# Kernel optimization log

Measured on AMD Instinct MI355X. Metric: run time of the kernel, lower is better.

Reference implementation:

```python
import math
import jax
import jax.numpy as jnp
from jax import lax
import numpy as np


D_MODEL = 2048
BATCH = 2
SEQ = 4096
DEPTH = 4

GRID_W = 64
CTX_LEN = 256
N_EVEN = (DEPTH + 1) // 2
N_ODD = DEPTH // 2
EPS = 1e-6

GLA_HEADS = 4
GLA_DK = 128
GLA_DV = 256
GLA_GATE_RANK = 16
GLA_TAU = 16.0
GLA_CHUNK = 64
SC_WIDTH = 1024
DA_HEADS = 8
DA_DQK = 64
DA_DV = 128
ROPE_BASE = 10000.0
ROPE_PAIRS = DA_DQK // 4
Q_BLOCK = 128
ML_HEADS = 4
ML_DK = 128
ML_DV = 256
ML_CHUNK = 64
D_FF = 5632

EVEN_SIZES = (GLA_HEADS * GLA_DK, GLA_HEADS * GLA_DK, GLA_HEADS * GLA_DV, GLA_HEADS * GLA_DV,
              2 * GLA_GATE_RANK, SC_WIDTH, SC_WIDTH, SC_WIDTH)
ODD_SIZES = (DA_HEADS * 2 * DA_DQK, DA_HEADS * 2 * DA_DQK, DA_HEADS * DA_DV,
             ML_HEADS * ML_DK, ML_HEADS * ML_DK, ML_HEADS * ML_DV, ML_HEADS * ML_DV, 4 * ML_HEADS)
EVEN_IN = sum(EVEN_SIZES)
ODD_IN = sum(ODD_SIZES)
EVEN_MIX = GLA_HEADS * GLA_DV + SC_WIDTH
ODD_MIX = DA_HEADS * DA_DV + ML_HEADS * ML_DV


def _rmsnorm(x, g):
    xf = x.astype(jnp.float32)
    y = xf * lax.rsqrt(jnp.mean(xf * xf, axis=-1, keepdims=True) + EPS)
    return (y * g.astype(jnp.float32)).astype(x.dtype)


def _dwconv3(x, w):
    xp = jnp.pad(x, ((0, 0), (1, 1), (0, 0)))
    return xp[:, :-2] * w[0] + xp[:, 1:-1] * w[1] + xp[:, 2:] * w[2]


def _split(a, sizes):
    idx = [int(i) for i in np.cumsum(sizes)[:-1]]
    return jnp.split(a, idx, axis=-1)


def _to_heads(a, h):
    b, n, _ = a.shape
    return a.reshape(b, n, h, -1).transpose(0, 2, 1, 3)


def _from_heads(a):
    b, h, n, d = a.shape
    return a.transpose(0, 2, 1, 3).reshape(b, n, h * d)


def _to_chunks(a, size):
    n = a.shape[2]
    a = a.reshape(a.shape[:2] + (n // size, size) + a.shape[3:])
    return jnp.moveaxis(a, 2, 0).astype(jnp.float32)


def _from_chunks(o):
    o = jnp.moveaxis(o, 0, 2)
    return o.reshape(o.shape[:2] + (-1, o.shape[-1]))


def _gla_scan(q, k, v, g, s0):
    L = GLA_CHUNK
    mask = jnp.tril(jnp.ones((L, L), dtype=bool))[:, :, None]

    def step(S, inp):
        qc, kc, vc, gc = inp
        b = jnp.cumsum(gc, axis=2)
        o_inter = jnp.einsum('bhld,bhde->bhle', qc * jnp.exp(b), S)
        rel = jnp.where(mask, b[:, :, :, None, :] - b[:, :, None, :, :], -jnp.inf)
        A = jnp.einsum('bhijd,bhjd->bhij', qc[:, :, :, None, :] * jnp.exp(rel), kc)
        o_intra = jnp.einsum('bhij,bhje->bhie', A, vc)
        b_last = b[:, :, -1:, :]
        S_new = jnp.exp(b_last[:, :, 0, :])[..., None] * S + jnp.einsum(
            'bhld,bhle->bhde', kc * jnp.exp(b_last - b), vc)
        return S_new, o_inter + o_intra

    S, o = lax.scan(step, s0, tuple(_to_chunks(a, L) for a in (q, k, v, g)))
    return _from_chunks(o), S


def _mlstm_scan(q, k, v, ig, fg, state):
    L = ML_CHUNK
    mask = jnp.tril(jnp.ones((L, L), dtype=bool))

    def step(carry, inp):
        C, n, m = carry
        qc, kc, vc, ic, fc = inp
        b = jnp.cumsum(jax.nn.log_sigmoid(fc), axis=-1)
        a = b + m[..., None]
        dmat = jnp.where(mask, b[..., :, None] - b[..., None, :] + ic[..., None, :], -jnp.inf)
        m_t = jnp.maximum(a, jnp.max(dmat, axis=-1))
        w_inter = jnp.exp(a - m_t)
        s = jnp.einsum('bhtd,bhsd->bhts', qc, kc) * jnp.exp(dmat - m_t[..., None])
        num = w_inter[..., None] * jnp.einsum('bhtd,bhde->bhte', qc, C) + jnp.einsum('bhts,bhse->bhte', s, vc)
        den = w_inter * jnp.einsum('bhtd,bhd->bht', qc, n) + jnp.sum(s, axis=-1)
        h = num / jnp.maximum(jnp.abs(den), jnp.exp(-m_t))[..., None]
        b_last = b[..., -1]
        g_s = b_last[..., None] - b + ic
        m_new = jnp.maximum(b_last + m, jnp.max(g_s, axis=-1))
        carry_decay = jnp.exp(b_last + m - m_new)
        w_s = jnp.exp(g_s - m_new[..., None])
        C_new = carry_decay[..., None, None] * C + jnp.einsum('bhs,bhsd,bhse->bhde', w_s, kc, vc)
        n_new = carry_decay[..., None] * n + jnp.einsum('bhs,bhsd->bhd', w_s, kc)
        return (C_new, n_new, m_new), h

    state, h = lax.scan(step, state, tuple(_to_chunks(a, L) for a in (q, k, v, ig, fg)))
    return _from_chunks(h), state


def _bidir_prefix_scan(scan_fn, init, ctx_fwd, lat_fwd, ctx_bwd, lat_bwd):
    flip = lambda t: tuple(jnp.flip(a, axis=2) for a in t)
    oc_f, st_f = scan_fn(*ctx_fwd, init)
    ol_f, _ = scan_fn(*lat_fwd, st_f)
    oc_b, st_b = scan_fn(*flip(ctx_bwd), init)
    ol_b, _ = scan_fn(*flip(lat_bwd), st_b)
    return oc_f + jnp.flip(oc_b, axis=2), ol_f + jnp.flip(ol_b, axis=2)


def _axial_rope_tables(n_lat):
    rows = n_lat // GRID_W
    row = jnp.repeat(jnp.arange(rows, dtype=jnp.float32), GRID_W)
    col = jnp.tile(jnp.arange(GRID_W, dtype=jnp.float32), rows)
    inv = jnp.power(ROPE_BASE, -jnp.arange(ROPE_PAIRS, dtype=jnp.float32) / ROPE_PAIRS)
    ang_r = row[:, None] * inv
    ang_c = col[:, None] * inv
    return (jnp.cos(ang_r), jnp.sin(ang_r), jnp.cos(ang_c), jnp.sin(ang_c))


def _rope_half(x, cos, sin):
    x1, x2 = jnp.split(x, 2, axis=-1)
    return jnp.concatenate([x1 * cos - x2 * sin, x1 * sin + x2 * cos], axis=-1)


def _axial_rope(x, tabs):
    cr, sr, cc, sc = (t[None, :, None, None, :] for t in tabs)
    xr, xc = jnp.split(x, 2, axis=-1)
    return jnp.concatenate([_rope_half(xr, cr, sr), _rope_half(xc, cc, sc)], axis=-1).astype(x.dtype)


def _diff_softmax(q, k, v, lam):
    s = jnp.einsum('bqhmd,bkhmd->bhmqk', q, k).astype(jnp.float32) * (DA_DQK ** -0.5)
    p = jax.nn.softmax(s, axis=-1)
    w = p[:, :, 0] - lam * p[:, :, 1]
    return jnp.einsum('bhqk,bkhe->bqhe', w.astype(v.dtype), v)


def _even_mixer(hc, hl, w_in, w_out, gate_w2, gate_b, gla_norm_g, sc_conv_w):
    def project(h):
        q, k, v, r, glr, sx, sb, scg = _split(h @ w_in, EVEN_SIZES)
        glr_f, glr_b = jnp.split(glr, 2, axis=-1)
        g_f = jax.nn.log_sigmoid(glr_f @ gate_w2[0] + gate_b[0]) / GLA_TAU
        g_b = jax.nn.log_sigmoid(glr_b @ gate_w2[1] + gate_b[1]) / GLA_TAU
        qkv = (_to_heads(q, GLA_HEADS) * (GLA_DK ** -0.5), _to_heads(k, GLA_HEADS), _to_heads(v, GLA_HEADS))
        conv_out = sb * _dwconv3(scg * sx, sc_conv_w)
        return qkv + (_to_heads(g_f, GLA_HEADS),), qkv + (_to_heads(g_b, GLA_HEADS),), r, conv_out

    fc, bc, rc, cc = project(hc)
    fl, bl, rl, cl = project(hl)
    bsz = hl.shape[0]
    init = jnp.zeros((bsz, GLA_HEADS, GLA_DK, GLA_DV), jnp.float32)
    oc, ol = _bidir_prefix_scan(_gla_scan, init, fc, fl, bc, bl)

    def finish(o, r, conv_out):
        o = _from_heads(_rmsnorm(o.astype(r.dtype), gla_norm_g)) * jax.nn.silu(r)
        return jnp.concatenate([o, conv_out], axis=-1) @ w_out

    return finish(oc, rc, cc), finish(ol, rl, cl)


def _odd_mixer(hc, hl, rope_tabs, layer, w_in, w_out, qn_g, kn_g, lam_p, subln_g,
               ml_conv_w, ml_gate_b, ml_norm_g):
    lam_init = 0.8 - 0.6 * math.exp(-0.3 * layer)
    lam = (jnp.exp(jnp.sum(lam_p[0] * lam_p[1]).astype(jnp.float32))
           - jnp.exp(jnp.sum(lam_p[2] * lam_p[3]).astype(jnp.float32)) + lam_init)

    def project(h, tabs):
        bsz, n, _ = h.shape
        dq, dk, dv, mq, mk, mv, mo, mg = _split(h @ w_in, ODD_SIZES)
        q = _rmsnorm(dq.reshape(bsz, n, DA_HEADS, 2, DA_DQK), qn_g)
        k = _rmsnorm(dk.reshape(bsz, n, DA_HEADS, 2, DA_DQK), kn_g)
        if tabs is not None:
            q = _axial_rope(q, tabs)
            k = _axial_rope(k, tabs)
        v = dv.reshape(bsz, n, DA_HEADS, DA_DV)
        mqk = jax.nn.silu(_dwconv3(jnp.concatenate([mq, mk], axis=-1), ml_conv_w))
        mq, mk = jnp.split(mqk, 2, axis=-1)
        gates = (mg + ml_gate_b).reshape(bsz, n, 2, 2, ML_HEADS)
        gates = jnp.moveaxis(gates, 1, -1).astype(jnp.float32)
        hq, hk, hv = _to_heads(mq, ML_HEADS), _to_heads(mk, ML_HEADS) * (ML_DK ** -0.5), _to_heads(mv, ML_HEADS)
        fwd = (hq, hk, hv, gates[:, 0, 0], gates[:, 0, 1])
        bwd = (hq, hk, hv, gates[:, 1, 0], gates[:, 1, 1])
        return (q, k, v), fwd, bwd, mo

    (qc, kc, vc), fc, bc, moc = project(hc, None)
    (ql, kl, vl), fl, bl, mol = project(hl, rope_tabs)

    da_c = _diff_softmax(qc, kc, vc, lam)
    bsz, n_lat = ql.shape[:2]
    k_all = jnp.concatenate([kc, kl], axis=1)
    v_all = jnp.concatenate([vc, vl], axis=1)
    qb = jnp.moveaxis(ql.reshape((bsz, n_lat // Q_BLOCK, Q_BLOCK) + ql.shape[2:]), 1, 0)
    da_l = lax.map(lambda qq: _diff_softmax(qq, k_all, v_all, lam), qb)
    da_l = jnp.moveaxis(da_l, 0, 1).reshape(bsz, n_lat, DA_HEADS, DA_DV)

    init = (jnp.zeros((bsz, ML_HEADS, ML_DK, ML_DV), jnp.float32),
            jnp.zeros((bsz, ML_HEADS, ML_DK), jnp.float32),
            jnp.zeros((bsz, ML_HEADS), jnp.float32))
    mc, ml = _bidir_prefix_scan(_mlstm_scan, init, fc, fl, bc, bl)

    def finish(da, m, mo):
        b_, n_ = da.shape[:2]
        da = (_rmsnorm(da, subln_g) * (1.0 - lam_init)).reshape(b_, n_, DA_HEADS * DA_DV)
        m = _from_heads(_rmsnorm(m.astype(mo.dtype), ml_norm_g)) * jax.nn.sigmoid(mo)
        return jnp.concatenate([da, m], axis=-1) @ w_out

    return finish(da_c, mc, moc), finish(da_l, ml, mol)


def _conv_ffn(h, w_up, conv_w, conv_b, w_down):
    gate, val = jnp.split(h @ w_up, 2, axis=-1)
    return (jax.nn.silu(_dwconv3(gate, conv_w) + conv_b) * val) @ w_down


def setup_inputs(seed: int = 0) -> dict:
    key = jax.random.key(seed)
    ks = iter(jax.random.split(key, 40))
    f32 = jnp.float32
    D = D_MODEL
    nrm = lambda shape, scale: scale * jax.random.normal(next(ks), shape, f32)
    gain = lambda shape: 1.0 + 0.02 * jax.random.normal(next(ks), shape, f32)
    ib = 0.1 * jax.random.normal(next(ks), (N_ODD, 2, 1, ML_HEADS), f32)
    fb = jax.random.uniform(next(ks), (N_ODD, 2, 1, ML_HEADS), f32, 3.0, 6.0)
    return {
        'x': nrm((BATCH, SEQ, D), 1.0),
        'c': nrm((BATCH, D), 1.0),
        'ctx': nrm((BATCH, CTX_LEN, D), 1.0),
# ... rest of the reference not shown
```

## Files before the change

### kernel.hip

```cpp
#include <hip/hip_runtime.h>
#include <cstdio>
#include <cstdint>
namespace pg8 {
#define PG8_LAS __attribute__((address_space(3)))
typedef unsigned short bf16_t;
typedef short bf16x8 __attribute__((ext_vector_type(8)));
typedef float f32x4 __attribute__((ext_vector_type(4)));
typedef unsigned u32x4 __attribute__((ext_vector_type(4)));
constexpr int BM = 256, BK = 64, HALF = 128, HTB = HALF * BK * 2  , STAGE_BYTES = 8 * HTB, NXCD = 8, WGM = 8;

__host__ __device__ __forceinline__ int lds_byte(int r, int c) { const int st = (r >> 4) * 2 + (c >> 5), rr = r & 15, cc = c & 31, ob = rr * 64 + cc * 2; return st * 1024 + (ob ^ (((ob >> 9) & 1) << 5)); }
__host__ __device__ __forceinline__ void stage_rc(int b, int& R, int& C) { const int st = b / 1024, sb = b % 1024, swz = sb ^ (((sb >> 9) & 1) << 5); R = (st >> 1) * 16 + swz / 64; C = (st & 1) * 32 + (swz % 64) / 2; }
__host__ __device__ __forceinline__ int perm32(int rho) { const int n = rho >> 4, i = rho & 15; return 8 * (i >> 2) + 4 * n + (i & 3); }

struct Unit { int pm, pn; };
struct Gemm { const bf16_t* A; const bf16_t* Bt; int M, N, K; };

struct StaticOrder {
    int nM, nN, nwg, G, c;
    __host__ __device__ void init(int M, int N, int G_, int c_) { nM = M / BM; nN = N / BM; nwg = nM * nN; G = G_; c = c_; }
    __host__ __device__ bool next(int i, Unit& u) const {
        const long L = (long)i * G + c; if (L >= nwg) return false;
        int wgid = (int)L; { const int q = nwg / NXCD, r = nwg % NXCD, xcd = wgid % NXCD, off = wgid / NXCD; wgid = (xcd < r ? xcd * (q + 1) : r * (q + 1) + (xcd - r) * q) + off; }
        const int nig = WGM * nN, gid = wgid / nig, fm = gid * WGM, gsz = (nM - fm) < WGM ? (nM - fm) : WGM;
        u.pm = fm + ((wgid % nig) % gsz); u.pn = (wgid % nig) / gsz; return true;
    }
    __device__ __forceinline__ void a_ready(const Unit&) const {}
    __device__ __forceinline__ void done(const Unit&) const {}
};
__device__ __forceinline__ unsigned cvt_pk_bf16(float lo, float hi) { unsigned r; asm volatile("v_cvt_pk_bf16_f32 %0, %1, %2" : "=v"(r) : "v"(lo), "v"(hi)); return r; }

struct EpiStore {
    static constexpr bool PERM = true, AFTER_DRAIN = false;
    bf16_t* O; int ldc;
    __device__ __forceinline__ void operator()(const f32x4 (&acc)[2][2][4][2], const Unit& u, int wr, int wc, int fr, int fq) const {
        const int row0 = u.pm * BM + wr * 64 + fr, col0 = u.pn * BM + wc * 32 + 8 * fq;
#pragma unroll
        for (int ai = 0; ai < 2; ++ai)
#pragma unroll
            for (int m = 0; m < 4; ++m) { bf16_t* rowp = O + (size_t)(row0 + ai * HALF + m * 16) * ldc + col0;
#pragma unroll
                for (int bj = 0; bj < 2; ++bj) { const f32x4 v0 = acc[ai][bj][m][0], v1 = acc[ai][bj][m][1];
                    u32x4 w; w.x = cvt_pk_bf16(v0[0], v0[1]); w.y = cvt_pk_bf16(v0[2], v0[3]); w.z = cvt_pk_bf16(v1[0], v1[1]); w.w = cvt_pk_bf16(v1[2], v1[3]);
                    *(u32x4*)(rowp + bj * HALF) = w; } }
    }
};
struct EpiResid {
    static constexpr bool PERM = false, AFTER_DRAIN = false;
    float* X; const float* gate; float* out; int final_;
    __device__ __forceinline__ void operator()(const f32x4 (&acc)[2][2][4][2], const Unit& u, int wr, int wc, int fr, int fq) const {
        if (final_ && u.pm >= 32) return;
        const int mi = u.pm < 32 ? (u.pm >> 4) : 2;
        const float* g = gate + (size_t)mi * 12288;
        const int row0 = u.pm * BM + wr * 64 + fr, col0 = u.pn * BM + wc * 32 + 4 * fq;
        f32x4 gv[2][2];
#pragma unroll
        for (int bj = 0; bj < 2; ++bj)
#pragma unroll
            for (int n = 0; n < 2; ++n) gv[bj][n] = *(const f32x4*)(g + col0 + bj * HALF + n * 16);
#pragma unroll
        for (int ai = 0; ai < 2; ++ai)
#pragma unroll
            for (int m = 0; m < 4; ++m) { const size_t ro = (size_t)(row0 + ai * HALF + m * 16) * 2048 + col0; const float* xr = X + ro; float* orow = (final_ ? out : X) + ro;
#pragma unroll
                for (int bj = 0; bj < 2; ++bj)
#pragma unroll
                    for (int n = 0; n < 2; ++n) { const f32x4 xv = *(const f32x4*)(xr + bj * HALF + n * 16); *(f32x4*)(orow + bj * HALF + n * 16) = xv + gv[bj][n] * acc[ai][bj][m][n]; } }
    }
};
template <class Epi, class Sched, bool ALIGN_EPI = false, bool SP2 = false>
__device__ __forceinline__ void gemm_phase(PG8_LAS unsigned char* lds, const Gemm g, const Sched& S, const Epi& E) {
    int tid = threadIdx.x; asm volatile("" : "+v"(tid));
    const int wid = __builtin_amdgcn_readfirstlane(tid >> 6), lane = tid & 63, wr = wid >> 2, wc = wid & 3, fr = lane & 15, fq = lane >> 4;
    const int K = g.K, nt = K / BK;
    unsigned voffA[2], voffB[2];
#pragma unroll
    for (int i = 0; i < 2; ++i) { int R, C; stage_rc(tid * 16 + i * 8192, R, C); const int Rb = Epi::PERM ? ((R & ~31) + perm32(R & 31)) : R;
        voffA[i] = (unsigned)(R * K + C) * 2u; voffB[i] = (unsigned)(Rb * K + C) * 2u; }
    const size_t kstep = (size_t)(BK * 2);
    const size_t hstep = (size_t)HALF * K * 2;
    const size_t tstep = 2 * hstep;
    const unsigned ldsw = (unsigned)wid * 1024u;
    const int aoff = lds_byte(wr * 64 + fr, fq * 8), boff = lds_byte(wc * 32 + fr, fq * 8);
#define PG8_SA(b, h) (((b) * 2 + (h)) * HTB)
#define PG8_SB(b, h) ((4 + (b) * 2 + (h)) * HTB)
#define PG8_STAGE(bufoff, gbase, voff) do { _Pragma("unroll") for (int _i = 0; _i < 2; ++_i) \
        __builtin_amdgcn_global_load_lds((const unsigned*)((const char*)(gbase) + (voff)[_i]), (PG8_LAS unsigned*)(lds + (bufoff) + ldsw + _i * 8192), 16, 0, 0); } while (0)
#define PG8_LDA(dst, b, h) do { _Pragma("unroll") for (int m = 0; m < 4; ++m) _Pragma("unroll") for (int k = 0; k < 2; ++k) dst[m][k] = *(const PG8_LAS bf16x8*)(lds + PG8_SA(b, h) + aoff + m * 2048 + k * 1024); } while (0)
#define PG8_LDB(dst, b, h) do { _Pragma("unroll") for (int n = 0; n < 2; ++n) _Pragma("unroll") for (int k = 0; k < 2; ++k) dst[n][k] = *(const PG8_LAS bf16x8*)(lds + PG8_SB(b, h) + boff + n * 2048 + k * 1024); } while (0)
#define PG8_MMA(ai, bj, At, Bt) do { __builtin_amdgcn_s_setprio(1); _Pragma("unroll") for (int m = 0; m < 4; ++m) _Pragma("unroll") for (int n = 0; n < 2; ++n) _Pragma("unroll") for (int k = 0; k < 2; ++k) \
        acc[ai][bj][m][n] = __builtin_amdgcn_mfma_f32_16x16x32_bf16(Bt[n][k], At[m][k], acc[ai][bj][m][n], 0, 0, 0); __builtin_amdgcn_s_setprio(0); } while (0)
#define PG8_WAIT_V(n) asm volatile("s_waitcnt vmcnt(" #n ")" ::: "memory")
#define PG8_WAIT_L(n) asm volatile("s_waitcnt lgkmcnt(" #n ")" ::: "memory")
#define PG8_BAR __builtin_amdgcn_s_barrier()
#define PG8_SCHED __builtin_amdgcn_sched_barrier(0)
    Unit cur, nxt; int ui = 0;
    if (!S.next(0, cur)) return;
    f32x4 acc[2][2][4][2];
#pragma unroll
    for (int a = 0; a < 2; ++a)
#pragma unroll
        for (int b = 0; b < 2; ++b)
#pragma unroll
            for (int m = 0; m < 4; ++m)
#pragma unroll
                for (int n = 0; n < 2; ++n) acc[a][b][m][n] = (f32x4){0.f, 0.f, 0.f, 0.f};
    bf16x8 At[4][2], B0[2][2], B1[2][2];
    const char* cA = (const char*)g.A + (size_t)cur.pm * tstep; const char* cB = (const char*)g.Bt + (size_t)cur.pn * tstep;
    S.a_ready(cur);
    if constexpr (SP2) {
        PG8_STAGE(PG8_SB(0, 0), cB, voffB); PG8_STAGE(PG8_SB(0, 1), cB + hstep, voffB); PG8_STAGE(PG8_SA(0, 0), cA, voffA); PG8_STAGE(PG8_SA(0, 1), cA + hstep, voffA);
        if (wr == 1) PG8_BAR;
// ... 185 lines not shown
__device__ __forceinline__ void unpack8(const v4u w, float (&f)[8]) { f[0] = bf_lo(w.x); f[1] = bf_hi(w.x); f[2] = bf_lo(w.y); f[3] = bf_hi(w.y); f[4] = bf_lo(w.z); f[5] = bf_hi(w.z); f[6] = bf_lo(w.w); f[7] = bf_hi(w.w); }
__device__ __forceinline__ v4u pack8(const float (&f)[8]) { v4u w; w.x = pk2(f[0], f[1]); w.y = pk2(f[2], f[3]); w.z = pk2(f[4], f[5]); w.w = pk2(f[6], f[7]); return w; }
__device__ __forceinline__ float silu_f(float x) { return x / (1.f + __expf(-x)); }
__device__ __forceinline__ float sigmoid_f(float x) { return 1.f / (1.f + __expf(-x)); }
__device__ __forceinline__ float logsig_f(float z) { return fminf(z, 0.f) - log1pf(__expf(-fabsf(z))); }
__device__ __forceinline__ float wave_sum(float v) {
#pragma unroll
    for (int o = 1; o < 64; o <<= 1) v += __shfl_xor(v, o);
    return v;
}
__device__ __forceinline__ float wave_max(float v) {
#pragma unroll
    for (int o = 1; o < 64; o <<= 1) v = fmaxf(v, __shfl_xor(v, o));
    return v;
}
__device__ __forceinline__ float wave_scan_sum(float v, int dir, int lane) {
#pragma unroll
    for (int o = 1; o < 64; o <<= 1) { const float up = __shfl_up(v, o), dn = __shfl_down(v, o); if (dir == 0) { if (lane >= o) v += up; } else { if (lane + o < 64) v += dn; } }
    return v;
}
__device__ __forceinline__ float wave_scan_max(float v, int dir, int lane) {
#pragma unroll
    for (int o = 1; o < 64; o <<= 1) { const float up = __shfl_up(v, o), dn = __shfl_down(v, o); if (dir == 0) { if (lane >= o) v = fmaxf(v, up); } else { if (lane + o < 64) v = fmaxf(v, dn); } }
    return v;
}
__device__ __forceinline__ bool seq_start(int r) { return r < NLATR ? (r & 4095) == 0 : ((r - NLATR) & 255) == 0; }

__device__ __forceinline__ bf16x8 frag_row(LAS const unsigned char* base, int stride, int row0, int k0, int lane) {
    return *(LAS const bf16x8*)(base + (row0 + (lane & 31)) * stride + (k0 + 8 * (lane >> 5)) * 2);
}
__device__ __forceinline__ s16x4 tr4(LAS const unsigned char* p) { return __builtin_amdgcn_ds_read_tr16_b64_v4i16((LAS s16x4*)p); }
__device__ __forceinline__ bf16x8 frag_tr(LAS const unsigned char* base, int stride, int k0, int col0, int lane) {
    const int h = lane >> 5, blk = (lane >> 4) & 1, q = (lane & 15) >> 2, p = lane & 3;
    LAS const unsigned char* a = base + (k0 + 8 * h + q) * stride + (col0 + 16 * blk + 4 * p) * 2;
    const s16x4 lo = tr4(a), hi = tr4(a + 4 * stride);
    return (bf16x8){lo[0], lo[1], lo[2], lo[3], hi[0], hi[1], hi[2], hi[3]};
}
__device__ __forceinline__ bf16x8 frag_tr_perm(LAS const unsigned char* base, int stride, int k0, int col0, int lane) {
    const int h = lane >> 5, blk = (lane >> 4) & 1, q = (lane & 15) >> 2, p = lane & 3;
    LAS const unsigned char* a = base + (k0 + 4 * h + q) * stride + (col0 + 16 * blk + 4 * p) * 2;
    const s16x4 lo = tr4(a), hi = tr4(a + 8 * stride);
    return (bf16x8){lo[0], lo[1], lo[2], lo[3], hi[0], hi[1], hi[2], hi[3]};
}
#define MFMA32(a, b, c) __builtin_amdgcn_mfma_f32_32x32x16_bf16((a), (b), (c), 0, 0, 0)
__device__ __forceinline__ f32x16 zero16() { f32x16 z;
#pragma unroll
    for (int i = 0; i < 16; ++i) z[i] = 0.f;
    return z; }
__device__ __forceinline__ void load_tile(LAS unsigned char* dst, int ls, const bf16* src, size_t ld, int rows, int cols, int tid) {
    const int cpr = cols >> 3, n = rows * cpr;
    for (int c = tid; c < n; c += NTHR) { const int r = c / cpr, cc = c - r * cpr; *(LAS v4u*)(dst + r * ls + cc * 16) = *(const v4u*)(src + (size_t)r * ld + cc * 8); }
}

__device__ __forceinline__ void transpose_item(const float* W, int K, int N, int Npad, bf16* WT, LAS float* scr, int item, int lane) {
    const int nblk = Npad / 32, kb = item / nblk, nb = item - kb * nblk, k0 = 64 * kb, n0 = 32 * nb;
    const int n = n0 + (lane & 31);
#pragma unroll 8
    for (int i = 0; i < 32; ++i) { const int kk = 2 * i + (lane >> 5); scr[kk * 33 + (lane & 31)] = n < N ? W[(size_t)(k0 + kk) * N + n] : 0.f; }
    asm volatile("s_waitcnt lgkmcnt(0)" ::: "memory");
    const int c = lane & 7;
#pragma unroll
    for (int j = 0; j < 4; ++j) { const int nn = (lane >> 3) + 8 * j; const LAS float* s = scr + (8 * c) * 33 + nn;
        v4u o; o.x = pk2(s[0 * 33], s[1 * 33]); o.y = pk2(s[2 * 33], s[3 * 33]); o.z = pk2(s[4 * 33], s[5 * 33]); o.w = pk2(s[6 * 33], s[7 * 33]);
        *(v4u*)(WT + (size_t)(n0 + nn) * K + k0 + 8 * c) = o; }
    asm volatile("s_waitcnt lgkmcnt(0)" ::: "memory");
}
__device__ __forceinline__ void tr_matrix(const float* W, int K, int N, int Npad, bf16* WT, LAS float* scr, int& off, int gw, int NGW, int lane) {
    const int nitems = (K / 64) * (Npad / 32);
    int start = (gw - off) % NGW; if (start < 0) start += NGW;
    for (int it = start; it < nitems; it += NGW) transpose_item(W, K, N, Npad, WT, scr, it, lane);
    off = (off + nitems) % NGW;
}
__device__ __forceinline__ void ph_prologue(const Args& a, unsigned char* ws, LAS unsigned char* lds, int tid, int lane, int wave, int bid, int G) {
    float* MOD = (float*)(ws + WS_MOD);
    LAS float* vec = (LAS float*)(lds + 73728);
    LAS float* red = (LAS float*)(lds + 98304);
    for (int e = tid; e < 3 * DM; e += NTHR) { const float v = e < 2 * DM ? a.in[1][e] : a.in[3][e - 2 * DM]; vec[e] = silu_f(v); }
    __syncthreads();
    for (int it = bid; it < 4 * 48; it += G) {
        const int layer = it / 48, cg = it - layer * 48, col = cg * 256 + 4 * lane;
        const float* W = a.in[4] + (size_t)layer * DM * 12288 + col;
        f32x4 a0 = {0.f, 0.f, 0.f, 0.f}, a1 = a0, a2 = a0;
#pragma unroll 8
        for (int k = 0; k < 256; ++k) { const int kk = 256 * wave + k; const f32x4 w4 = *(const f32x4*)(W + (size_t)kk * 12288);
            a0 += w4 * vec[kk]; a1 += w4 * vec[DM + kk]; a2 += w4 * vec[2 * DM + kk]; }
        *(LAS f32x4*)(red + (wave * 3 + 0) * 256 + 4 * lane) = a0; *(LAS f32x4*)(red + (wave * 3 + 1) * 256 + 4 * lane) = a1; *(LAS f32x4*)(red + (wave * 3 + 2) * 256 + 4 * lane) = a2;
        __syncthreads();
        for (int e = tid; e < 768; e += NTHR) { const int j = e >> 8, c = e & 255; float s = a.in[5][layer * 12288 + cg * 256 + c];
#pragma unroll
            for (int w = 0; w < 8; ++w) s += red[(w * 3 + j) * 256 + c];
            MOD[(size_t)(layer * 3 + j) * 12288 + cg * 256 + c] = s; }
        __syncthreads();
    }
    if (bid == G - 1) { float* rope = (float*)(ws + WS_ROPE);
        for (int e = tid; e < 1024; e += NTHR) { const int pos = e >> 4, f = e & 15; const float inv = powf(10000.f, -(float)f / 16.f), ang = (float)pos * inv; rope[e] = cosf(ang); rope[1024 + e] = sinf(ang); } }
    { f32x4* XS = (f32x4*)(ws + WS_XS); const f32x4* x4 = (const f32x4*)a.in[0]; const f32x4* c4 = (const f32x4*)a.in[2];
      const int nl = NLATR * DM / 4, nt = MR * DM / 4;
      for (int e = bid * NTHR + tid; e < nt; e += G * NTHR) XS[e] = e < nl ? x4[e] : c4[e - nl]; }
    LAS float* scr = (LAS float*)(lds + wave * 8448);
    const int gw = bid * NWAVES + wave, NGW = G * NWAVES; int off = 0;
    for (int layer = 0; layer < 4; ++layer) {
        const int li = layer >> 1; unsigned char* wb = ws + WS_W + (size_t)layer * W_LAYER;
        if (layer & 1) tr_matrix(a.in[14] + (size_t)li * DM * ODIN, DM, ODIN, NINP, (bf16*)wb, scr, off, gw, NGW, lane);
        else           tr_matrix(a.in[8] + (size_t)li * DM * EVIN, DM, EVIN, NINP, (bf16*)wb, scr, off, gw, NGW, lane);
        tr_matrix((layer & 1 ? a.in[15] : a.in[9]) + (size_t)li * DM * DM, DM, DM, DM, (bf16*)(wb + W_OUT), scr, off, gw, NGW, lane);
        tr_matrix(a.in[23] + (size_t)layer * DM * NUP, DM, NUP, NUP, (bf16*)(wb + W_UP), scr, off, gw, NGW, lane);
        tr_matrix(a.in[26] + (size_t)layer * DFF * DM, DFF, DM, DM, (bf16*)(wb + W_DN), scr, off, gw, NGW, lane);
    }
}

__device__ __forceinline__ void ph_norm(const float* XS, const float* ng, const float* msh, const float* msc, bf16* H, int gw, int NGW, int lane) {
    for (int row = gw; row < MR; row += NGW) {
        const int mi = row < NLATR ? (row >> 12) : 2;
        const f32x4* xr = (const f32x4*)(XS + (size_t)row * DM) + lane;
        f32x4 v[8]; float ss = 0.f;
#pragma unroll
        for (int j = 0; j < 8; ++j) { v[j] = xr[64 * j]; ss += (v[j].x * v[j].x + v[j].y * v[j].y) + (v[j].z * v[j].z + v[j].w * v[j].w); }
        const float r = rsqrtf(wave_sum(ss) * (1.f / DM) + EPS);
#pragma unroll
        for (int j = 0; j < 8; ++j) { const int col = 4 * lane + 256 * j;
            const f32x4 g4 = *(const f32x4*)(ng + col), sc4 = *(const f32x4*)(msc + (size_t)mi * 12288 + col), sh4 = *(const f32x4*)(msh + (size_t)mi * 12288 + col);
            const f32x4 y = v[j] * r * g4 * (sc4 + 1.f) + sh4;
            v2u o; o.x = pk2(y.x, y.y); o.y = pk2(y.z, y.w);
            *(v2u*)(H + (size_t)row * DM + col) = o; }
    }
}

template <int MODE>
__device__ __forceinline__ void ph_conv(const bf16* SRC, const float* cw, const float* cb, bf16* DST, int gtid, int NT) {
    constexpr int NC = MODE == 0 ? DFF : 1024, NCG = NC / 8, NRB = MR / 16;
    constexpr int LDS_ = MODE == 0 ? NUP : NINP, LDD = MODE == 0 ? DFF : (MODE == 1 ? DM : 1024);
    for (int it = gtid; it < NRB * NCG; it += NT) {
        const int rb = it / NCG, cg = it - rb * NCG, r0 = rb * 16, c0 = cg * 8;
        float w0[8], w1[8], w2[8], bb[8];
#pragma unroll
        for (int j = 0; j < 8; ++j) { w0[j] = cw[c0 + j]; w1[j] = cw[NC + c0 + j]; w2[j] = cw[2 * NC + c0 + j]; bb[j] = MODE == 0 ? cb[c0 + j] : 0.f; }
        auto ld = [&](int r, float (&f)[8]) {
            if (MODE == 0) { unpack8(*(const v4u*)(SRC + (size_t)r * LDS_ + c0), f); }
            else if (MODE == 1) { float s1[8], s2[8]; unpack8(*(const v4u*)(SRC + (size_t)r * LDS_ + 3104 + c0), s1); unpack8(*(const v4u*)(SRC + (size_t)r * LDS_ + 5152 + c0), s2);
#pragma unroll
                for (int j = 0; j < 8; ++j) f[j] = s1[j] * s2[j]; }
            else { unpack8(*(const v4u*)(SRC + (size_t)r * LDS_ + 3072 + c0), f); }
        };
        float prev[8], cur[8], nxt[8];
        if (!seq_start(r0)) ld(r0 - 1, prev); else {
#pragma unroll
            for (int j = 0; j < 8; ++j) prev[j] = 0.f; }
        ld(r0, cur);
#pragma unroll 2
        for (int i = 0; i < 16; ++i) {
            const int r = r0 + i;
            if (i < 15 || !seq_start(r0 + 16)) ld(r + 1, nxt); else {
#pragma unroll
                for (int j = 0; j < 8; ++j) nxt[j] = 0.f; }
            float o[8];
            if (MODE == 0) { float vv[8]; unpack8(*(const v4u*)(SRC + (size_t)r * LDS_ + DFF + c0), vv);
#pragma unroll
                for (int j = 0; j < 8; ++j) o[j] = silu_f(w0[j] * prev[j] + w1[j] * cur[j] + w2[j] * nxt[j] + bb[j]) * vv[j]; }
            else if (MODE == 1) { float vv[8]; unpack8(*(const v4u*)(SRC + (size_t)r * LDS_ + 4128 + c0), vv);
#pragma unroll
// ... 286 lines not shown
            *(LAS v4u*)(Vt + c0r * 272 + c0c * 16) = vr0; *(LAS v4u*)(Vt + (32 + c0r) * 272 + c0c * 16) = vr1; };
        gload(0); lstore(0);
        __syncthreads();
        for (int kt = 0; kt < nkt; ++kt) {
            const bool more = kt + 1 < nkt;
            if (more) gload(kt + 1);
            LAS const unsigned char* Kt = lds + (kt & 1) * 17408; LAS const unsigned char* Vt = lds + 34816 + (kt & 1) * 17408;
#pragma unroll
            for (int kb = 0; kb < 2; ++kb) {
                f32x16 S = zero16();
#pragma unroll
                for (int ks = 0; ks < 4; ++ks) { const bf16x8 a0 = frag_row(Kt, 272, 32 * kb, 64 * mp + 16 * ks, lane); S = MFMA32(a0, Qf[ks], S); }
                unsigned pf[8]; float lacc = 0.f;
#pragma unroll
                for (int i = 0; i < 8; ++i) { const float e0 = __builtin_amdgcn_exp2f(S[2 * i] + negm2), e1 = __builtin_amdgcn_exp2f(S[2 * i + 1] + negm2); lacc += e0 + e1; pf[i] = pk2(e0, e1); }
                ls += lacc;
                const bf16x8 P0 = __builtin_bit_cast(bf16x8, (v4u){pf[0], pf[1], pf[2], pf[3]}), P1 = __builtin_bit_cast(bf16x8, (v4u){pf[4], pf[5], pf[6], pf[7]});
#pragma unroll
                for (int dt = 0; dt < 4; ++dt) { const bf16x8 av0 = frag_tr_perm(Vt, 272, 32 * kb, 32 * dt, lane), av1 = frag_tr_perm(Vt, 272, 32 * kb + 16, 32 * dt, lane);
                    O[dt] = MFMA32(av0, P0, O[dt]); O[dt] = MFMA32(av1, P1, O[dt]); }
            }
            if (more) lstore((kt + 1) & 1);
            __syncthreads();
        }
        const float l = ls + __shfl_xor(ls, 32);
        if (mp == 1) { const float sc = lam / l;
#pragma unroll
            for (int dt = 0; dt < 4; ++dt)
#pragma unroll
                for (int i = 0; i < 16; ++i) Ex[(32 * wq + r) * 132 + 32 * dt + (i & 3) + 8 * (i >> 2) + 4 * h] = O[dt][i] * sc; }
        __syncthreads();
        if (mp == 0) { const float a0 = 1.f / l; float ss = 0.f;
#pragma unroll
            for (int dt = 0; dt < 4; ++dt)
#pragma unroll
                for (int i = 0; i < 16; ++i) { const float v = O[dt][i] * a0 - Ex[(32 * wq + r) * 132 + 32 * dt + (i & 3) + 8 * (i >> 2) + 4 * h]; O[dt][i] = v; ss += v * v; }
            ss += __shfl_xor(ss, 32);
            const float rn = rsqrtf(ss * (1.f / 128.f) + EPS) * (1.f - p.lam_init);
            bf16* dst = p.MIX + (size_t)qrow * DM + hd * 128;
#pragma unroll
            for (int dt = 0; dt < 4; ++dt)
#pragma unroll
                for (int g4 = 0; g4 < 4; ++g4) { const int dv0 = 32 * dt + 8 * g4 + 4 * h; const f32x4 sg = *(const f32x4*)(p.subg + dv0);
                    v2u o; o.x = pk2(O[dt][4 * g4] * rn * sg.x, O[dt][4 * g4 + 1] * rn * sg.y); o.y = pk2(O[dt][4 * g4 + 2] * rn * sg.z, O[dt][4 * g4 + 3] * rn * sg.w);
                    *(v2u*)(dst + dv0) = o; } }
        __syncthreads();
    }
}

#ifndef PHASE_MASK
#define PHASE_MASK 0xFFFFFFu
#endif
#define PM(j) ((PHASE_MASK >> (j)) & 1u)
#define PHASE_BEGIN int tid = tid0, lane = lane0; asm volatile("" : "+v"(tid), "+v"(lane)); int wave = wave0, bid = bid0, G = G0; asm volatile("" : "+s"(wave), "+s"(bid), "+s"(G)); \
    unsigned char* ws = ws0; asm volatile("" : "+s"(ws)); const int gw = bid * NWAVES + wave, NGW = G * NWAVES, gtid = bid * NTHR + tid, NT = G * NTHR; (void)gw; (void)NGW; (void)gtid; (void)NT; (void)lane;
__device__ __forceinline__ void fill_scanp(ScanP& sp, const Args& a, unsigned char* ws, int li, bool even) {
    sp.P = (const bf16*)(ws + WS_P); sp.MQK = (const bf16*)(ws + WS_MQK); sp.MIX = (bf16*)(ws + WS_MIX);
    sp.gw2 = a.in[10] + (size_t)li * 2 * 16 * 512; sp.gb = a.in[11] + (size_t)li * 2 * 512; sp.mgb = a.in[21] + (size_t)li * 16;
    sp.ng = even ? a.in[12] + (size_t)li * 256 : a.in[22] + (size_t)li * 256;
    sp.DSTp = (float*)(ws + WS_DST); sp.SSTp = (bf16*)(ws + WS_SST); sp.GAM = (float*)(ws + WS_SM + SM_GAM); sp.DN = (float*)(ws + WS_SM + SM_DN); sp.NIN = (float*)(ws + WS_SM + SM_NIN);
    sp.BL = (float*)(ws + WS_SM + SM_BL); sp.ML = (float*)(ws + WS_SM + SM_ML); sp.MINp = (float*)(ws + WS_SM + SM_MIN);
}
__global__ void __launch_bounds__(NTHR, 2) fwd_kernel(Args a) {
    extern __shared__ __attribute__((aligned(16))) unsigned char lds_raw[];
    LAS unsigned char* lds = (LAS unsigned char*)lds_raw;
    const int tid0 = threadIdx.x, lane0 = tid0 & 63, wave0 = __builtin_amdgcn_readfirstlane(tid0 >> 6), bid0 = blockIdx.x, G0 = gridDim.x;
    unsigned char* ws0 = a.ws;
    volatile LAS unsigned* MISC = (volatile LAS unsigned*)(lds + MISC_OFF);
    if (tid0 < 32) MISC[tid0] = 0u;
    __syncthreads();
    XcdBarrier bar = xcd_barrier_post((unsigned*)(ws0 + WS_CTL) + CW_BAR + a.li * XCD_BAR_WORDS, MISC + 8);
    const int lo = a.ph_lo, hi = a.ph_hi;
#define IN(k) (lo <= (k) && (k) < hi)
#define SEAM(k) do { if (IN(k) && IN((k) + 1)) xcd_barrier(bar); } while (0)

    if (PM(11) && IN(0)) { PHASE_BEGIN; ph_prologue(a, ws, lds, tid, lane, wave, bid, G); }
    SEAM(0);
    for (int layer = 0; layer < NLAYERS; ++layer) {
        const int pb = 1 + layer * PPL, li = layer >> 1; const bool even = (layer & 1) == 0;
        const size_t mod_off = WS_MOD + (size_t)layer * 3 * 12288 * 4;
        const size_t wb_off = WS_W + (size_t)layer * W_LAYER;

        if (PM(0) && IN(pb + 0)) { PHASE_BEGIN; const float* mod = (const float*)(ws + mod_off);
            ph_norm((const float*)(ws + WS_XS), a.in[6] + (size_t)layer * DM, mod + 0 * DM, mod + 1 * DM, (bf16*)(ws + WS_H), gw, NGW, lane); }
        SEAM(pb + 0);
        if (PM(1) && IN(pb + 1)) { PHASE_BEGIN; pg8::Gemm g{(const bf16*)(ws + WS_H), (const bf16*)(ws + wb_off), MR, NINP, DM}; pg8::StaticOrder S; S.init(MR, NINP, G, bid); pg8::EpiStore E{(bf16*)(ws + WS_P), NINP};
            pg8::gemm_phase<pg8::EpiStore, pg8::StaticOrder, true, true>(lds, g, S, E); }
        SEAM(pb + 1);
        if (PM(2) && IN(pb + 2)) {
            if (even) {
                if (PM(12)) { PHASE_BEGIN; ph_conv<1>((const bf16*)(ws + WS_P), a.in[13] + (size_t)li * 3 * 1024, nullptr, (bf16*)(ws + WS_MIX), gtid, NT); }
                if (PM(13)) { PHASE_BEGIN; ScanP sp; fill_scanp(sp, a, ws, li, even); ph_scan_local<0>(sp, lds, tid, lane, wave, bid, G); }
            } else {
                if (PM(14)) { PHASE_BEGIN; ph_qkprep((const bf16*)(ws + WS_P), a.in[16] + (size_t)li * 64, a.in[17] + (size_t)li * 64, (const float*)(ws + WS_ROPE), (bf16*)(ws + WS_QR), (bf16*)(ws + WS_KR), gw, NGW, lane); }
                if (PM(15)) { PHASE_BEGIN; ph_conv<2>((const bf16*)(ws + WS_P), a.in[20] + (size_t)li * 3 * 1024, nullptr, (bf16*)(ws + WS_MQK), gtid, NT); }
            }
        }
        SEAM(pb + 2);
        if (PM(3) && IN(pb + 3)) { if (!even) { PHASE_BEGIN; ScanP sp; fill_scanp(sp, a, ws, li, even); ph_scan_local<1>(sp, lds, tid, lane, wave, bid, G); } }
        SEAM(pb + 3);
        if (PM(4) && IN(pb + 4)) { PHASE_BEGIN; ScanP sp; fill_scanp(sp, a, ws, li, even); if (even) ph_scan_carry<0>(sp, gtid, NT); else ph_scan_carry<1>(sp, gtid, NT); }
        SEAM(pb + 4);
        if (PM(5) && IN(pb + 5)) {
            if (even) { if (PM(16)) { PHASE_BEGIN; ScanP sp; fill_scanp(sp, a, ws, li, even); ph_scan_out<0>(sp, lds, tid, lane, wave, bid, G); } }
            else {
                if (PM(17)) { PHASE_BEGIN; AttnP ap{(const bf16*)(ws + WS_QR), (const bf16*)(ws + WS_KR), (const bf16*)(ws + WS_P), (bf16*)(ws + WS_MIX), a.in[18] + (size_t)li * 256, a.in[19] + (size_t)li * 128, a.in[16] + (size_t)li * 64, a.in[17] + (size_t)li * 64, 0.8f - 0.6f * expf(-0.3f * (float)layer)};
                    ph_attn(ap, lds, tid, lane, wave, bid, G); }
                if (PM(18)) { PHASE_BEGIN; ScanP sp; fill_scanp(sp, a, ws, li, even); ph_scan_out<1>(sp, lds, tid, lane, wave, bid, G); }
            }
        }
        SEAM(pb + 5);
        if (PM(6) && IN(pb + 6)) { PHASE_BEGIN; pg8::Gemm g{(const bf16*)(ws + WS_MIX), (const bf16*)(ws + wb_off + W_OUT), MR, DM, DM}; pg8::StaticOrder S; S.init(MR, DM, G, bid);
            pg8::EpiResid E{(float*)(ws + WS_XS), (const float*)(ws + mod_off) + 2 * DM, nullptr, 0};
            pg8::gemm_phase<pg8::EpiResid, pg8::StaticOrder, true, true>(lds, g, S, E); }
        SEAM(pb + 6);
        if (PM(7) && IN(pb + 7)) { PHASE_BEGIN; const float* mod = (const float*)(ws + mod_off);
            ph_norm((const float*)(ws + WS_XS), a.in[7] + (size_t)layer * DM, mod + 3 * DM, mod + 4 * DM, (bf16*)(ws + WS_H), gw, NGW, lane); }
        SEAM(pb + 7);
        if (PM(8) && IN(pb + 8)) { PHASE_BEGIN; pg8::Gemm g{(const bf16*)(ws + WS_H), (const bf16*)(ws + wb_off + W_UP), MR, NUP, DM}; pg8::StaticOrder S; S.init(MR, NUP, G, bid); pg8::EpiStore E{(bf16*)(ws + WS_U), NUP};
            pg8::gemm_phase<pg8::EpiStore, pg8::StaticOrder, true, true>(lds, g, S, E); }
        SEAM(pb + 8);
        if (PM(9) && IN(pb + 9)) { PHASE_BEGIN; ph_conv<0>((const bf16*)(ws + WS_U), a.in[24] + (size_t)layer * 3 * DFF, a.in[25] + (size_t)layer * DFF, (bf16*)(ws + WS_ACT), gtid, NT); }
        SEAM(pb + 9);
        if (PM(10) && IN(pb + 10)) { PHASE_BEGIN; pg8::Gemm g{(const bf16*)(ws + WS_ACT), (const bf16*)(ws + wb_off + W_DN), MR, DM, DFF}; pg8::StaticOrder S; S.init(MR, DM, G, bid);
            pg8::EpiResid E{(float*)(ws + WS_XS), (const float*)(ws + mod_off) + 5 * DM, a.out, layer == NLAYERS - 1 ? 1 : 0};
            pg8::gemm_phase<pg8::EpiResid, pg8::StaticOrder, true, true>(lds, g, S, E); }
        if (layer < NLAYERS - 1) SEAM(pb + 10);
    }
#undef IN
#undef SEAM
}

extern "C" void kernel_launch(void* const* d_in, const int* in_sizes, int n_in, void* d_out, int out_size, void* d_ws, size_t ws_size, hipStream_t stream) {
    static int grid = 0;
    if (grid == 0) {
        int dev = 0, cus = 0;
        if (n_in != 27 || out_size != NLATR * DM || ws_size < WS_END) { fprintf(stderr, "kernel_launch: unexpected problem (n_in %d out %d ws %zu)\n", n_in, out_size, ws_size); grid = -1; return; }
        if (hipGetDevice(&dev) != hipSuccess || hipDeviceGetAttribute(&cus, hipDeviceAttributeMultiprocessorCount, dev) != hipSuccess) { grid = -1; return; }
        if (hipFuncSetAttribute((const void*)fwd_kernel, hipFuncAttributeMaxDynamicSharedMemorySize, LDS_BYTES) != hipSuccess) { fprintf(stderr, "kernel_launch: hipFuncSetAttribute failed\n"); grid = -1; return; }
        int per_cu = 0;
        if (hipOccupancyMaxActiveBlocksPerMultiprocessor(&per_cu, (const void*)fwd_kernel, NTHR, LDS_BYTES) != hipSuccess || per_cu < 1) fprintf(stderr, "kernel_launch: occupancy query reports %d\n", per_cu);
        (void)hipGetLastError();
        grid = cus;
    }
    if (grid < 0) return;
    (void)hipMemsetAsync((char*)d_ws + WS_CTL, 0, CTL_BYTES, stream);
    Args a{};
    for (int i = 0; i < 27; ++i) a.in[i] = (const float*)d_in[i];
    a.out = (float*)d_out; a.ws = (unsigned char*)d_ws; a.pad = 0;
#if ONE_LAUNCH
    a.ph_lo = 0; a.ph_hi = 1 + NLAYERS * PPL; a.li = 0;
    hipLaunchKernelGGL(fwd_kernel, dim3(grid), dim3(NTHR), LDS_BYTES, stream, a);
#else
    for (int p = 0; p < 1 + NLAYERS * PPL; ++p) {
        const int k = p == 0 ? 0 : (p - 1) % PPL, layer = p == 0 ? 0 : (p - 1) / PPL;
        if (p > 0 && k == 3 && (layer & 1) == 0) continue;
        a.ph_lo = p; a.ph_hi = p + 1; a.li = p;
        hipLaunchKernelGGL(fwd_kernel, dim3(grid), dim3(NTHR), LDS_BYTES, stream, a);
    }
#endif
}
```

Measured before the change: 6.903 ms.

## Software-pipeline weight transpose prologue and widen modulation GEMV parallelism

```diff
diff --git a/kernel.hip b/kernel.hip
--- a/kernel.hip
+++ b/kernel.hip
@@ -47,7 +47,7 @@
 };
 struct EpiResid {
     static constexpr bool PERM = false, AFTER_DRAIN = false;
-    float* X; const float* gate; float* out; int final_;
+    float* X; const float* gate; float* out; int final_; int dry;
     __device__ __forceinline__ void operator()(const f32x4 (&acc)[2][2][4][2], const Unit& u, int wr, int wc, int fr, int fq) const {
         if (final_ && u.pm >= 32) return;
         const int mi = u.pm < 32 ? (u.pm >> 4) : 2;
@@ -58,6 +58,7 @@
         for (int bj = 0; bj < 2; ++bj)
 #pragma unroll
             for (int n = 0; n < 2; ++n) gv[bj][n] = *(const f32x4*)(g + col0 + bj * HALF + n * 16);
+        if (dry && gv[0][0][0] != 1.2345e30f) return;
 #pragma unroll
         for (int ai = 0; ai < 2; ++ai)
 #pragma unroll
@@ -349,24 +350,32 @@
     for (int c = tid; c < n; c += NTHR) { const int r = c / cpr, cc = c - r * cpr; *(LAS v4u*)(dst + r * ls + cc * 16) = *(const v4u*)(src + (size_t)r * ld + cc * 8); }
 }
 
-__device__ __forceinline__ void transpose_item(const float* W, int K, int N, int Npad, bf16* WT, LAS float* scr, int item, int lane) {
-    const int nblk = Npad / 32, kb = item / nblk, nb = item - kb * nblk, k0 = 64 * kb, n0 = 32 * nb;
-    const int n = n0 + (lane & 31);
-#pragma unroll 8
-    for (int i = 0; i < 32; ++i) { const int kk = 2 * i + (lane >> 5); scr[kk * 33 + (lane & 31)] = n < N ? W[(size_t)(k0 + kk) * N + n] : 0.f; }
+struct TrItem { const float* W; bf16* WT; int K, N, k0, n0; };
+__device__ __forceinline__ void tr_issue(const TrItem& t, f32x4 (&v)[8], int lane) {
+    const int n = t.n0 + 4 * (lane & 7);
+#pragma unroll
+    for (int i = 0; i < 8; ++i) { const int kk = 8 * i + (lane >> 3); v[i] = n < t.N ? *(const f32x4*)(t.W + (size_t)(t.k0 + kk) * t.N + n) : (f32x4){0.f, 0.f, 0.f, 0.f}; }
+}
+__device__ __forceinline__ void tr_finish(const TrItem& t, const f32x4 (&v)[8], LAS float* scr, int lane) {
+#pragma unroll
+    for (int i = 0; i < 8; ++i) { const int kk = 8 * i + (lane >> 3); LAS float* d = scr + kk * 33 + 4 * (lane & 7); d[0] = v[i].x; d[1] = v[i].y; d[2] = v[i].z; d[3] = v[i].w; }
     asm volatile("s_waitcnt lgkmcnt(0)" ::: "memory");
     const int c = lane & 7;
 #pragma unroll
     for (int j = 0; j < 4; ++j) { const int nn = (lane >> 3) + 8 * j; const LAS float* s = scr + (8 * c) * 33 + nn;
         v4u o; o.x = pk2(s[0 * 33], s[1 * 33]); o.y = pk2(s[2 * 33], s[3 * 33]); o.z = pk2(s[4 * 33], s[5 * 33]); o.w = pk2(s[6 * 33], s[7 * 33]);
-        *(v4u*)(WT + (size_t)(n0 + nn) * K + k0 + 8 * c) = o; }
+        *(v4u*)(t.WT + (size_t)(t.n0 + nn) * t.K + t.k0 + 8 * c) = o; }
     asm volatile("s_waitcnt lgkmcnt(0)" ::: "memory");
 }
-__device__ __forceinline__ void tr_matrix(const float* W, int K, int N, int Npad, bf16* WT, LAS float* scr, int& off, int gw, int NGW, int lane) {
-    const int nitems = (K / 64) * (Npad / 32);
-    int start = (gw - off) % NGW; if (start < 0) start += NGW;
-    for (int it = start; it < nitems; it += NGW) transpose_item(W, K, N, Npad, WT, scr, it, lane);
-    off = (off + nitems) % NGW;
+__device__ __forceinline__ void tr_decode(const Args& a, unsigned char* ws, int g, TrItem& t) {
+    const int layer = g / 25344; int r = g - layer * 25344; const int li = layer >> 1;
+    unsigned char* wb = ws + WS_W + (size_t)layer * W_LAYER;
+    int nblk;
+    if (r < 6400) { if (layer & 1) { t.W = a.in[14] + (size_t)li * DM * ODIN; t.N = ODIN; } else { t.W = a.in[8] + (size_t)li * DM * EVIN; t.N = EVIN; } t.WT = (bf16*)wb; t.K = DM; nblk = NINP / 32; }
+    else if ((r -= 6400) < 2048) { t.W = (layer & 1 ? a.in[15] : a.in[9]) + (size_t)li * DM * DM; t.N = DM; t.WT = (bf16*)(wb + W_OUT); t.K = DM; nblk = DM / 32; }
+    else if ((r -= 2048) < 11264) { t.W = a.in[23] + (size_t)layer * DM * NUP; t.N = NUP; t.WT = (bf16*)(wb + W_UP); t.K = DM; nblk = NUP / 32; }
+    else { r -= 11264; t.W = a.in[26] + (size_t)layer * DFF * DM; t.N = DM; t.WT = (bf16*)(wb + W_DN); t.K = DFF; nblk = DM / 32; }
+    const int kb = r / nblk, nb = r - kb * nblk; t.k0 = 64 * kb; t.n0 = 32 * nb;
 }
 __device__ __forceinline__ void ph_prologue(const Args& a, unsigned char* ws, LAS unsigned char* lds, int tid, int lane, int wave, int bid, int G) {
     float* MOD = (float*)(ws + WS_MOD);
@@ -374,35 +383,39 @@
     LAS float* red = (LAS float*)(lds + 98304);
     for (int e = tid; e < 3 * DM; e += NTHR) { const float v = e < 2 * DM ? a.in[1][e] : a.in[3][e - 2 * DM]; vec[e] = silu_f(v); }
     __syncthreads();
-    for (int it = bid; it < 4 * 48; it += G) {
-        const int layer = it / 48, cg = it - layer * 48, col = cg * 256 + 4 * lane;
+    for (int it = bid; it < 4 * 192; it += G) {
+        const int layer = it / 192, cg = it - layer * 192, col = cg * 64 + 4 * (lane & 15), rq = lane >> 4;
         const float* W = a.in[4] + (size_t)layer * DM * 12288 + col;
         f32x4 a0 = {0.f, 0.f, 0.f, 0.f}, a1 = a0, a2 = a0;
-#pragma unroll 8
-        for (int k = 0; k < 256; ++k) { const int kk = 256 * wave + k; const f32x4 w4 = *(const f32x4*)(W + (size_t)kk * 12288);
+#pragma unroll 16
+        for (int i = 0; i < 64; ++i) { const int kk = 256 * wave + 4 * i + rq; const f32x4 w4 = *(const f32x4*)(W + (size_t)kk * 12288);
             a0 += w4 * vec[kk]; a1 += w4 * vec[DM + kk]; a2 += w4 * vec[2 * DM + kk]; }
-        *(LAS f32x4*)(red + (wave * 3 + 0) * 256 + 4 * lane) = a0; *(LAS f32x4*)(red + (wave * 3 + 1) * 256 + 4 * lane) = a1; *(LAS f32x4*)(red + (wave * 3 + 2) * 256 + 4 * lane) = a2;
+#pragma unroll
+        for (int e = 0; e < 4; ++e) { a0[e] += __shfl_xor(a0[e], 16); a0[e] += __shfl_xor(a0[e], 32); a1[e] += __shfl_xor(a1[e], 16); a1[e] += __shfl_xor(a1[e], 32); a2[e] += __shfl_xor(a2[e], 16); a2[e] += __shfl_xor(a2[e], 32); }
+        if (lane < 16) { *(LAS f32x4*)(red + (wave * 3 + 0) * 64 + 4 * lane) = a0; *(LAS f32x4*)(red + (wave * 3 + 1) * 64 + 4 * lane) = a1; *(LAS f32x4*)(red + (wave * 3 + 2) * 64 + 4 * lane) = a2; }
         __syncthreads();
-        for (int e = tid; e < 768; e += NTHR) { const int j = e >> 8, c = e & 255; float s = a.in[5][layer * 12288 + cg * 256 + c];
-#pragma unroll
-            for (int w = 0; w < 8; ++w) s += red[(w * 3 + j) * 256 + c];
-            MOD[(size_t)(layer * 3 + j) * 12288 + cg * 256 + c] = s; }
+        if (tid < 192) { const int j = tid >> 6, c = tid & 63; float s = a.in[5][layer * 12288 + cg * 64 + c];
+#pragma unroll
+            for (int w = 0; w < 8; ++w) s += red[(w * 3 + j) * 64 + c];
+            MOD[(size_t)(layer * 3 + j) * 12288 + cg * 64 + c] = s; }
         __syncthreads();
     }
     if (bid == G - 1) { float* rope = (float*)(ws + WS_ROPE);
         for (int e = tid; e < 1024; e += NTHR) { const int pos = e >> 4, f = e & 15; const float inv = powf(10000.f, -(float)f / 16.f), ang = (float)pos * inv; rope[e] = cosf(ang); rope[1024 + e] = sinf(ang); } }
     { f32x4* XS = (f32x4*)(ws + WS_XS); const f32x4* x4 = (const f32x4*)a.in[0]; const f32x4* c4 = (const f32x4*)a.in[2];
-      const int nl = NLATR * DM / 4, nt = MR * DM / 4;
-      for (int e = bid * NTHR + tid; e < nt; e += G * NTHR) XS[e] = e < nl ? x4[e] : c4[e - nl]; }
+      const int nl = NLATR * DM / 4, nt = MR * DM / 4, NTt = G * NTHR;
+      for (int e = bid * NTHR + tid; e < nt; e += 2 * NTt) { const int e1 = e + NTt; const f32x4 v0 = e < nl ? x4[e] : c4[e - nl]; f32x4 v1 = v0; if (e1 < nt) v1 = e1 < nl ? x4[e1] : c4[e1 - nl]; XS[e] = v0; if (e1 < nt) XS[e1] = v1; } }
     LAS float* scr = (LAS float*)(lds + wave * 8448);
-    const int gw = bid * NWAVES + wave, NGW = G * NWAVES; int off = 0;
-    for (int layer = 0; layer < 4; ++layer) {
-        const int li = layer >> 1; unsigned char* wb = ws + WS_W + (size_t)layer * W_LAYER;
-        if (layer & 1) tr_matrix(a.in[14] + (size_t)li * DM * ODIN, DM, ODIN, NINP, (bf16*)wb, scr, off, gw, NGW, lane);
-        else           tr_matrix(a.in[8] + (size_t)li * DM * EVIN, DM, EVIN, NINP, (bf16*)wb, scr, off, gw, NGW, lane);
-        tr_matrix((layer & 1 ? a.in[15] : a.in[9]) + (size_t)li * DM * DM, DM, DM, DM, (bf16*)(wb + W_OUT), scr, off, gw, NGW, lane);
-        tr_matrix(a.in[23] + (size_t)layer * DM * NUP, DM, NUP, NUP, (bf16*)(wb + W_UP), scr, off, gw, NGW, lane);
-        tr_matrix(a.in[26] + (size_t)layer * DFF * DM, DFF, DM, DM, (bf16*)(wb + W_DN), scr, off, gw, NGW, lane);
+    const int gw = bid * NWAVES + wave, NGW = G * NWAVES;
+    constexpr int NITEMS = 4 * 25344;
+    TrItem cur, nxt; f32x4 va[8], vb[8];
+    int g = gw;
+    if (g < NITEMS) { tr_decode(a, ws, g, cur); tr_issue(cur, va, lane); }
+    while (g < NITEMS) {
+        const int g1 = g + NGW; if (g1 < NITEMS) { tr_decode(a, ws, g1, nxt); tr_issue(nxt, vb, lane); }
+        tr_finish(cur, va, scr, lane);
+        const int g2 = g1 + NGW; if (g1 < NITEMS) { if (g2 < NITEMS) { tr_decode(a, ws, g2, cur); tr_issue(cur, va, lane); } tr_finish(nxt, vb, scr, lane); }
+        g = g2;
     }
 }
 
@@ -795,6 +808,12 @@
 #define PHASE_MASK 0xFFFFFFu
 #endif
 #define PM(j) ((PHASE_MASK >> (j)) & 1u)
+#ifndef REP_MASK
+#define REP_MASK 0u
+#endif
+#define REPS(j) ((((REP_MASK) >> (j)) & 1u) ? 2 : 1)
+#define PH_BEGIN(j, k) if (PM(j) && IN(k)) for (int rep_ = 0; rep_ < REPS(j); ++rep_) { if (rep_) xcd_barrier(bar);
+#define PH_END }
 #define PHASE_BEGIN int tid = tid0, lane = lane0; asm volatile("" : "+v"(tid), "+v"(lane)); int wave = wave0, bid = bid0, G = G0; asm volatile("" : "+s"(wave), "+s"(bid), "+s"(G)); \
     unsigned char* ws = ws0; asm volatile("" : "+s"(ws)); const int gw = bid * NWAVES + wave, NGW = G * NWAVES, gtid = bid * NTHR + tid, NT = G * NTHR; (void)gw; (void)NGW; (void)gtid; (void)NT; (void)lane;
 __device__ __forceinline__ void fill_scanp(ScanP& sp, const Args& a, unsigned char* ws, int li, bool even) {
@@ -817,20 +836,20 @@
 #define IN(k) (lo <= (k) && (k) < hi)
 #define SEAM(k) do { if (IN(k) && IN((k) + 1)) xcd_barrier(bar); } while (0)
 
-    if (PM(11) && IN(0)) { PHASE_BEGIN; ph_prologue(a, ws, lds, tid, lane, wave, bid, G); }
+    PH_BEGIN(11, 0) PHASE_BEGIN; ph_prologue(a, ws, lds, tid, lane, wave, bid, G); PH_END
     SEAM(0);
     for (int layer = 0; layer < NLAYERS; ++layer) {
         const int pb = 1 + layer * PPL, li = layer >> 1; const bool even = (layer & 1) == 0;
         const size_t mod_off = WS_MOD + (size_t)layer * 3 * 12288 * 4;
         const size_t wb_off = WS_W + (size_t)layer * W_LAYER;
 
-        if (PM(0) && IN(pb + 0)) { PHASE_BEGIN; const float* mod = (const float*)(ws + mod_off);
+        PH_BEGIN(0, pb + 0) PHASE_BEGIN; const float* mod = (const float*)(ws + mod_off);
             ph_norm((const float*)(ws + WS_XS), a.in[6] + (size_t)layer * DM, mod + 0 * DM, mod + 1 * DM, (bf16*)(ws + WS_H), gw, NGW, lane); }
         SEAM(pb + 0);
-        if (PM(1) && IN(pb + 1)) { PHASE_BEGIN; pg8::Gemm g{(const bf16*)(ws + WS_H), (const bf16*)(ws + wb_off), MR, NINP, DM}; pg8::StaticOrder S; S.init(MR, NINP, G, bid); pg8::EpiStore E{(bf16*)(ws + WS_P), NINP};
+        PH_BEGIN(1, pb + 1) PHASE_BEGIN; pg8::Gemm g{(const bf16*)(ws + WS_H), (const bf16*)(ws + wb_off), MR, NINP, DM}; pg8::StaticOrder S; S.init(MR, NINP, G, bid); pg8::EpiStore E{(bf16*)(ws + WS_P), NINP};
             pg8::gemm_phase<pg8::EpiStore, pg8::StaticOrder, true, true>(lds, g, S, E); }
         SEAM(pb + 1);
-        if (PM(2) && IN(pb + 2)) {
+        PH_BEGIN(2, pb + 2)
             if (even) {
                 if (PM(12)) { PHASE_BEGIN; ph_conv<1>((const bf16*)(ws + WS_P), a.in[13] + (size_t)li * 3 * 1024, nullptr, (bf16*)(ws + WS_MIX), gtid, NT); }
                 if (PM(13)) { PHASE_BEGIN; ScanP sp; fill_scanp(sp, a, ws, li, even); ph_scan_local<0>(sp, lds, tid, lane, wave, bid, G); }
@@ -840,11 +859,11 @@
             }
         }
         SEAM(pb + 2);
-        if (PM(3) && IN(pb + 3)) { if (!even) { PHASE_BEGIN; ScanP sp; fill_scanp(sp, a, ws, li, even); ph_scan_local<1>(sp, lds, tid, lane, wave, bid, G); } }
+        PH_BEGIN(3, pb + 3) if (!even) { PHASE_BEGIN; ScanP sp; fill_scanp(sp, a, ws, li, even); ph_scan_local<1>(sp, lds, tid, lane, wave, bid, G); } }
         SEAM(pb + 3);
-        if (PM(4) && IN(pb + 4)) { PHASE_BEGIN; ScanP sp; fill_scanp(sp, a, ws, li, even); if (even) ph_scan_carry<0>(sp, gtid, NT); else ph_scan_carry<1>(sp, gtid, NT); }
+        PH_BEGIN(4, pb + 4) PHASE_BEGIN; ScanP sp; fill_scanp(sp, a, ws, li, even); if (even) ph_scan_carry<0>(sp, gtid, NT); else ph_scan_carry<1>(sp, gtid, NT); }
         SEAM(pb + 4);
-        if (PM(5) && IN(pb + 5)) {
+        PH_BEGIN(5, pb + 5)
             if (even) { if (PM(16)) { PHASE_BEGIN; ScanP sp; fill_scanp(sp, a, ws, li, even); ph_scan_out<0>(sp, lds, tid, lane, wave, bid, G); } }
             else {
                 if (PM(17)) { PHASE_BEGIN; AttnP ap{(const bf16*)(ws + WS_QR), (const bf16*)(ws + WS_KR), (const bf16*)(ws + WS_P), (bf16*)(ws + WS_MIX), a.in[18] + (size_t)li * 256, a.in[19] + (size_t)li * 128, a.in[16] + (size_t)li * 64, a.in[17] + (size_t)li * 64, 0.8f - 0.6f * expf(-0.3f * (float)layer)};
@@ -853,20 +872,20 @@
             }
         }
         SEAM(pb + 5);
-        if (PM(6) && IN(pb + 6)) { PHASE_BEGIN; pg8::Gemm g{(const bf16*)(ws + WS_MIX), (const bf16*)(ws + wb_off + W_OUT), MR, DM, DM}; pg8::StaticOrder S; S.init(MR, DM, G, bid);
-            pg8::EpiResid E{(float*)(ws + WS_XS), (const float*)(ws + mod_off) + 2 * DM, nullptr, 0};
+        PH_BEGIN(6, pb + 6) PHASE_BEGIN; pg8::Gemm g{(const bf16*)(ws + WS_MIX), (const bf16*)(ws + wb_off + W_OUT), MR, DM, DM}; pg8::StaticOrder S; S.init(MR, DM, G, bid);
+            pg8::EpiResid E{(float*)(ws + WS_XS), (const float*)(ws + mod_off) + 2 * DM, nullptr, 0, rep_};
             pg8::gemm_phase<pg8::EpiResid, pg8::StaticOrder, true, true>(lds, g, S, E); }
         SEAM(pb + 6);
-        if (PM(7) && IN(pb + 7)) { PHASE_BEGIN; const float* mod = (const float*)(ws + mod_off);
+        PH_BEGIN(7, pb + 7) PHASE_BEGIN; const float* mod = (const float*)(ws + mod_off);
             ph_norm((const float*)(ws + WS_XS), a.in[7] + (size_t)layer * DM, mod + 3 * DM, mod + 4 * DM, (bf16*)(ws + WS_H), gw, NGW, lane); }
         SEAM(pb + 7);
-        if (PM(8) && IN(pb + 8)) { PHASE_BEGIN; pg8::Gemm g{(const bf16*)(ws + WS_H), (const bf16*)(ws + wb_off + W_UP), MR, NUP, DM}; pg8::StaticOrder S; S.init(MR, NUP, G, bid); pg8::EpiStore E{(bf16*)(ws + WS_U), NUP};
+        PH_BEGIN(8, pb + 8) PHASE_BEGIN; pg8::Gemm g{(const bf16*)(ws + WS_H), (const bf16*)(ws + wb_off + W_UP), MR, NUP, DM}; pg8::StaticOrder S; S.init(MR, NUP, G, bid); pg8::EpiStore E{(bf16*)(ws + WS_U), NUP};
             pg8::gemm_phase<pg8::EpiStore, pg8::StaticOrder, true, true>(lds, g, S, E); }
         SEAM(pb + 8);
-        if (PM(9) && IN(pb + 9)) { PHASE_BEGIN; ph_conv<0>((const bf16*)(ws + WS_U), a.in[24] + (size_t)layer * 3 * DFF, a.in[25] + (size_t)layer * DFF, (bf16*)(ws + WS_ACT), gtid, NT); }
+        PH_BEGIN(9, pb + 9) PHASE_BEGIN; ph_conv<0>((const bf16*)(ws + WS_U), a.in[24] + (size_t)layer * 3 * DFF, a.in[25] + (size_t)layer * DFF, (bf16*)(ws + WS_ACT), gtid, NT); }
         SEAM(pb + 9);
-        if (PM(10) && IN(pb + 10)) { PHASE_BEGIN; pg8::Gemm g{(const bf16*)(ws + WS_ACT), (const bf16*)(ws + wb_off + W_DN), MR, DM, DFF}; pg8::StaticOrder S; S.init(MR, DM, G, bid);
-            pg8::EpiResid E{(float*)(ws + WS_XS), (const float*)(ws + mod_off) + 5 * DM, a.out, layer == NLAYERS - 1 ? 1 : 0};
+        PH_BEGIN(10, pb + 10) PHASE_BEGIN; pg8::Gemm g{(const bf16*)(ws + WS_ACT), (const bf16*)(ws + wb_off + W_DN), MR, DM, DFF}; pg8::StaticOrder S; S.init(MR, DM, G, bid);
+            pg8::EpiResid E{(float*)(ws + WS_XS), (const float*)(ws + mod_off) + 5 * DM, a.out, layer == NLAYERS - 1 ? 1 : 0, rep_};
             pg8::gemm_phase<pg8::EpiResid, pg8::StaticOrder, true, true>(lds, g, S, E); }
         if (layer < NLAYERS - 1) SEAM(pb + 10);
     }
```

Measured after the change: 6.417 ms. -7.0%, faster.
